# Kernel tuning notes

Hardware: AMD Instinct MI355X
Metric: run time of the kernel (lower is better)

Reference implementation:

```python
"""Hybrid parallel-branch residual block for a chunk-causal streaming encoder (1 layer).

Inputs:
  x       (BATCH, SEQ, D_MODEL) float32  residual stream
  c       (BATCH, D_MODEL)      float32  per-sequence conditioning vector
  weights stacked with a leading DEPTH axis (see setup_inputs)
Output:
  y       (BATCH, SEQ, D_MODEL) float32

Per layer:
  mod = silu(c) @ W_ada + b_ada -> (shift, scale, gate) for the mixer and FFN sub-layers
  h   = RMSNorm(x) * (1 + scale_mix) + shift_mix
  one combined projection h @ W_in -> [conv-in | B | C | Q | K | V | gate_A | gate_B]
  branch A: y_A = W_outA( B * causal_dwconv3( C * u ) )
  branch B: differential attention, ALiBi bias, block-causal chunk mask,
            A = softmax(Q1 K1^T + bias) - lambda * softmax(Q2 K2^T + bias), per-head RMSNorm
  merged = sigmoid(gate_A) * y_A + sigmoid(gate_B) * y_B ; x += gate_mix * (merged @ W_out)
  x += gate_ffn * SwiGLU( RMSNorm(x) * (1 + scale_ffn) + shift_ffn )
Final RMSNorm.
"""
import math
import jax, jax.numpy as jnp
from jax import lax

D_MODEL = 1024
BATCH = 4
SEQ = 8192
DEPTH = 1

CHUNK = 64
Q_BLOCK = 128
CONV_WIDTH = 3
D_CONV = D_MODEL // 2
N_HEADS_DIFF = 4
DH_DIFF = 64
DV_DIFF = 2 * DH_DIFF
D_ATTN = N_HEADS_DIFF * DV_DIFF
D_FF = ((8 * D_MODEL // 3 + 255) // 256) * 256
EPS = 1e-6
NEG_INF = -1e30
COLS_CONV = 3 * D_CONV
COLS_ATTN = 3 * D_ATTN
COLS_GATES = 2 * D_MODEL
D_IN_TOTAL = COLS_CONV + COLS_ATTN + COLS_GATES


def rms_norm(x, g):
    xf = x.astype(jnp.float32)
    y = xf * lax.rsqrt(jnp.mean(xf * xf, axis=-1, keepdims=True) + EPS)
    return y.astype(x.dtype) * g


def alibi_slopes(n_heads):
    return jnp.asarray([2.0 ** (-8.0 * (i + 1) / n_heads) for i in range(n_heads)], dtype=jnp.float32)


def lambda_init_for(layer_idx):
    return 0.8 - 0.6 * math.exp(-0.3 * layer_idx)


def causal_depthwise_conv(u, w):
    S = u.shape[1]
    k = w.shape[0]
    up = jnp.pad(u, ((0, 0), (k - 1, 0), (0, 0)))
    out = up[:, 0:S] * w[0]
    for i in range(1, k):
        out = out + up[:, i:i + S] * w[i]
    return out


def short_conv_branch(u, gb, gc, conv_w, w_out_a):
    z = causal_depthwise_conv(gc * u, conv_w)
    return (gb * z) @ w_out_a


def diff_attention_branch(q, k, v, lam, subln_g, lambda_init, w_out_b):
    Bsz, S = q.shape[0], q.shape[1]
    nblk = S // Q_BLOCK
    scale = 1.0 / math.sqrt(DH_DIFF)
    slopes = alibi_slopes(N_HEADS_DIFF)
    kpos = jnp.arange(S, dtype=jnp.int32)
    kchunk = kpos // CHUNK
    q_blocks = jnp.moveaxis(q.reshape(Bsz, nblk, Q_BLOCK, N_HEADS_DIFF, 2, DH_DIFF), 1, 0)
    qpos_blocks = kpos.reshape(nblk, Q_BLOCK)

    def one_block(args):
        qb, qpos = args
        s = jnp.einsum('bqhcd,bkhcd->bhcqk', qb.astype(jnp.float32), k.astype(jnp.float32)) * scale
        dist = jnp.abs(qpos[:, None] - kpos[None, :]).astype(jnp.float32)
        bias = -slopes[:, None, None] * dist[None]
        allowed = kchunk[None, :] <= (qpos // CHUNK)[:, None]
        s = jnp.where(allowed[None, None, None], s + bias[None, :, None], NEG_INF)
        p = jax.nn.softmax(s, axis=-1)
        a = (p[:, :, 0] - lam * p[:, :, 1]).astype(v.dtype)
        return jnp.einsum('bhqk,bkhe->bqhe', a, v)

    o = lax.map(one_block, (q_blocks, qpos_blocks))
    o = jnp.moveaxis(o, 0, 1).reshape(Bsz, S, N_HEADS_DIFF, DV_DIFF)
    o = rms_norm(o, subln_g) * (1.0 - lambda_init)
    return o.reshape(Bsz, S, D_ATTN) @ w_out_b


def swiglu(h, w_gate, w_up, w_down):
    return (jax.nn.silu(h @ w_gate) * (h @ w_up)) @ w_down


def setup_inputs(seed: int = 0) -> dict:
    key = jax.random.key(seed)
    ks = jax.random.split(key, 24)
    n = jax.random.normal
    L, D = DEPTH, D_MODEL
    return {
        "x": n(ks[0], (BATCH, SEQ, D), jnp.float32),
        "c": n(ks[1], (BATCH, D), jnp.float32),
        "w_ada": n(ks[2], (L, D, 6 * D), jnp.float32) * (0.2 * D ** -0.5),
        "b_ada": n(ks[3], (L, 6 * D), jnp.float32) * 0.02,
        "g_mix": 1.0 + 0.05 * n(ks[4], (L, D), jnp.float32),
        "w_in": n(ks[5], (L, D, D_IN_TOTAL), jnp.float32) * D ** -0.5,
        "conv_w": n(ks[6], (L, CONV_WIDTH, D_CONV), jnp.float32) * CONV_WIDTH ** -0.5,
        "w_out_a": n(ks[7], (L, D_CONV, D), jnp.float32) * D_CONV ** -0.5,
        "lambda_q1": n(ks[8], (L, DH_DIFF), jnp.float32) * 0.1,
        "lambda_k1": n(ks[9], (L, DH_DIFF), jnp.float32) * 0.1,
        "lambda_q2": n(ks[10], (L, DH_DIFF), jnp.float32) * 0.1,
        "lambda_k2": n(ks[11], (L, DH_DIFF), jnp.float32) * 0.1,
        "subln_g": 1.0 + 0.05 * n(ks[12], (L, DV_DIFF), jnp.float32),
        "w_out_b": n(ks[13], (L, D_ATTN, D), jnp.float32) * D_ATTN ** -0.5,
        "w_out": n(ks[14], (L, D, D), jnp.float32) * D ** -0.5,
        "g_ffn": 1.0 + 0.05 * n(ks[15], (L, D), jnp.float32),
        "w_gate": n(ks[16], (L, D, D_FF), jnp.float32) * D ** -0.5,
        "w_up": n(ks[17], (L, D, D_FF), jnp.float32) * D ** -0.5,
        "w_down": n(ks[18], (L, D_FF, D), jnp.float32) * D_FF ** -0.5,
        "g_final": 1.0 + 0.05 * n(ks[19], (D,), jnp.float32),
    }


def reference(x, c, w_ada, b_ada, g_mix, w_in, conv_w, w_out_a, lambda_q1, lambda_k1,
              lambda_q2, lambda_k2, subln_g, w_out_b, w_out, g_ffn, w_gate, w_up, w_down,
              g_final):
    Bsz, S, D = x.shape
    for l in range(DEPTH):
        lambda_init = lambda_init_for(l + 1)
        mod = jax.nn.silu(c) @ w_ada[l] + b_ada[l]
        sh_m, sc_m, gt_m, sh_f, sc_f, gt_f = [m[:, None, :] for m in jnp.split(mod, 6, axis=-1)]

        h = rms_norm(x, g_mix[l]) * (1.0 + sc_m) + sh_m
        proj = h @ w_in[l]
        p_conv = proj[..., :COLS_CONV]
        p_attn = proj[..., COLS_CONV:COLS_CONV + COLS_ATTN]
        p_gate = proj[..., COLS_CONV + COLS_ATTN:]

        u, gb, gc = jnp.split(p_conv, 3, axis=-1)
        y_a = short_conv_branch(u, gb, gc, conv_w[l], w_out_a[l])

        q, k, v = jnp.split(p_attn, 3, axis=-1)
        q = q.reshape(Bsz, S, N_HEADS_DIFF, 2, DH_DIFF)
        k = k.reshape(Bsz, S, N_HEADS_DIFF, 2, DH_DIFF)
        v = v.reshape(Bsz, S, N_HEADS_DIFF, DV_DIFF)
        lam = (jnp.exp(jnp.sum(lambda_q1[l].astype(jnp.float32) * lambda_k1[l].astype(jnp.float32)))
               - jnp.exp(jnp.sum(lambda_q2[l].astype(jnp.float32) * lambda_k2[l].astype(jnp.float32)))
               + lambda_init)
        y_b = diff_attention_branch(q, k, v, lam, subln_g[l], lambda_init, w_out_b[l])

        g_a, g_b = jnp.split(p_gate, 2, axis=-1)
        merged = jax.nn.sigmoid(g_a) * y_a + jax.nn.sigmoid(g_b) * y_b
        x = x + gt_m * (merged @ w_out[l])

        h2 = rms_norm(x, g_ffn[l]) * (1.0 + sc_f) + sh_f
        x = x + gt_f * swiglu(h2, w_gate[l], w_up[l], w_down[l])
    return rms_norm(x, g_final)
```

## Files before the change

kernel.hip:

```cpp
#include <hip/hip_runtime.h>
#include <hip/hip_cooperative_groups.h>
#include <cstdio>
#include <cstdint>
namespace cg = cooperative_groups;

#define LAS __attribute__((address_space(3)))
typedef unsigned short bf16_t;
typedef short bf16x8 __attribute__((ext_vector_type(8)));
typedef float f32x4 __attribute__((ext_vector_type(4)));
typedef float f32x2 __attribute__((ext_vector_type(2)));
typedef float f32x16 __attribute__((ext_vector_type(16)));
typedef unsigned u32x4 __attribute__((ext_vector_type(4)));
typedef unsigned u32x2 __attribute__((ext_vector_type(2)));
typedef __bf16 bf16x2_t __attribute__((ext_vector_type(2)));
typedef _Float16 h16x4 __attribute__((ext_vector_type(4)));

constexpr int BATCH = 4, SEQ = 8192, DM = 1024, M = BATCH * SEQ;
constexpr int DIN = 5120, NP = 4608  , DC = 512, DA = 512, FF = 2816, NGU = 2 * FF;
constexpr int NHEAD = 4;
constexpr float EPS = 1e-6f;
constexpr float LOG2E = 1.4426950408889634f;
constexpr float QSCALE = 0.125f * LOG2E;
constexpr int PC_U = 0, PC_GB = 512, PC_GC = 1024, PC_Q = 1536, PC_K = 2048, PC_GA = 2560, PC_GBT = 3584;
constexpr int PP = 2560;

constexpr size_t MiB = 1u << 20;
constexpr size_t WS_MOD = 1 * MiB;
constexpr size_t WS_WIN = 2 * MiB;
constexpr size_t WS_WOA = 12 * MiB;
constexpr size_t WS_WOB = 13 * MiB;
constexpr size_t WS_WOUT = 14 * MiB;
constexpr size_t WS_WGU = 16 * MiB;
constexpr size_t WS_WD = 27 * MiB;
constexpr size_t WS_RSS = 34 * MiB;
constexpr size_t WS_XN = 40 * MiB;
constexpr size_t WS_PROJ = 104 * MiB;
constexpr int VTP = M + 64;
constexpr size_t WS_VT = 392 * MiB;
constexpr size_t WS_CONVA = 425 * MiB;
constexpr size_t WS_ATTNO = 457 * MiB;
constexpr size_t WS_END = 489 * MiB;

constexpr int CW_QUEUE = 8192, CW_NRM = 8320, CW_CNT1 = 16384, CW_CNT2 = 20480;
constexpr int LDS_BYTES = 147456;
constexpr int NTHREADS = 512;

#define LOG2E_ 1.4426950408889634f
__device__ __forceinline__ unsigned cvtpk(float lo, float hi) { f32x2 v = {lo, hi}; bf16x2_t b = __builtin_convertvector(v, bf16x2_t); return __builtin_bit_cast(unsigned, b); }
__device__ __forceinline__ float bf_lo(unsigned w) { return __uint_as_float(w << 16); }
__device__ __forceinline__ float bf_hi(unsigned w) { return __uint_as_float(w & 0xffff0000u); }
__device__ __forceinline__ float sigmoid_f(float v) { return __builtin_amdgcn_rcpf(1.f + __builtin_amdgcn_exp2f(-LOG2E_ * v)); }
__device__ __forceinline__ float silu_f(float v) { return v * __builtin_amdgcn_rcpf(1.f + __builtin_amdgcn_exp2f(-LOG2E_ * v)); }
__device__ __forceinline__ float wave_sum(float v) {
#pragma unroll
    for (int o = 1; o < 64; o <<= 1) v += __shfl_xor(v, o);
    return v;
}

namespace pg8 {
constexpr int BM = 256, BK = 64, HALF = 128, HTB = HALF * BK * 2, STAGE_BYTES = 8 * HTB, NXCD = 8, WGM = 8;
__host__ __device__ __forceinline__ int lds_byte(int r, int c) { const int st = (r >> 4) * 2 + (c >> 5), rr = r & 15, cc = c & 31, ob = rr * 64 + cc * 2; return st * 1024 + (ob ^ (((ob >> 9) & 1) << 5)); }
__host__ __device__ __forceinline__ void stage_rc(int b, int& R, int& C) { const int st = b / 1024, sb = b % 1024, swz = sb ^ (((sb >> 9) & 1) << 5); R = (st >> 1) * 16 + swz / 64; C = (st & 1) * 32 + (swz % 64) / 2; }
__host__ __device__ __forceinline__ int perm32(int rho) { const int n = rho >> 4, i = rho & 15; return 8 * (i >> 2) + 4 * n + (i & 3); }

struct Unit { int pm, pn, kind; };
struct Gemm { const bf16_t* A; const bf16_t* Bt; int M, N, K; const bf16_t* A1 = nullptr; const bf16_t* Bt1 = nullptr; };

struct StaticOrder {
    int nM, nN, nwg, G, c;
    __host__ __device__ void init(int M_, int N_, int G_, int c_) { nM = M_ / BM; nN = N_ / BM; nwg = nM * nN; G = G_; c = c_; }
    __host__ __device__ bool next(int i, Unit& u) const {
        const long L = (long)i * G + c; if (L >= nwg) return false;
        int wgid = (int)L; { const int q = nwg / NXCD, r = nwg % NXCD, xcd = wgid % NXCD, off = wgid / NXCD; wgid = (xcd < r ? xcd * (q + 1) : r * (q + 1) + (xcd - r) * q) + off; }
        const int nig = WGM * nN, gid = wgid / nig, fm = gid * WGM, gsz = (nM - fm) < WGM ? (nM - fm) : WGM;
        u.pm = fm + ((wgid % nig) % gsz); u.pn = (wgid % nig) / gsz; u.kind = 0; return true;
    }
    __device__ __forceinline__ void a_ready(const Unit&) const {}
    __device__ __forceinline__ void done(const Unit&) const {}
};

struct ChainOrder {
    StaticOrder base;
    __host__ __device__ void init(int M_, int N_, int G_, int c_) { base.init(M_, N_, G_, c_); }
    __host__ __device__ bool next(int i, Unit& u) const { if (!base.next(i >> 1, u)) return false; u.kind = i & 1; return true; }
    __device__ __forceinline__ void a_ready(const Unit&) const {}
    __device__ __forceinline__ void done(const Unit&) const {}
};


template <bool TRACK> struct EpiStore {
    static constexpr bool PERM = true, AFTER_DRAIN = false, CHAIN = false;
    bf16_t* O; int ldc; int qt0, qt1, kt1; float qscale; unsigned* nrm;
    unsigned char* GQ = nullptr; int gt0 = 1 << 30;
    __device__ __forceinline__ void operator()(const f32x4 (&acc)[2][2][4][2], const Unit& u, int wr, int wc, int fr, int fq) const {
        const int row0 = u.pm * BM + wr * 64 + fr, col0 = u.pn * BM + wc * 32 + 8 * fq;
        if (u.pn >= gt0) {
            const int gc0 = (u.pn - gt0) * BM + wc * 32 + 8 * fq;
#pragma unroll
            for (int ai = 0; ai < 2; ++ai)
#pragma unroll
                for (int m = 0; m < 4; ++m) { unsigned char* rowp = GQ + (size_t)(row0 + ai * HALF + m * 16) * 2048 + gc0;
#pragma unroll
                    for (int bj = 0; bj < 2; ++bj) { unsigned wlo = 0u, whi = 0u;
#pragma unroll
                        for (int j = 0; j < 4; ++j) {
                            const float s0 = sigmoid_f(acc[ai][bj][m][0][j]) * 255.f, s1 = sigmoid_f(acc[ai][bj][m][1][j]) * 255.f;
                            const unsigned q0 = (unsigned)__builtin_fmaxf(__builtin_rintf(s0), 1.f), q1 = (unsigned)__builtin_fmaxf(__builtin_rintf(s1), 1.f);
                            wlo |= q0 << (8 * j); whi |= q1 << (8 * j); }
                        *(u32x2*)(rowp + bj * HALF) = (u32x2){wlo, whi}; } }
            return;
        }
        const bool isq = (u.pn >= qt0 && u.pn < qt1), isk = (u.pn >= qt1 && u.pn < kt1);
        const float sc = isq ? qscale : 1.f;
        float rmax = 0.f;
#pragma unroll
        for (int ai = 0; ai < 2; ++ai)
#pragma unroll
            for (int m = 0; m < 4; ++m) { bf16_t* rowp = O + (size_t)(row0 + ai * HALF + m * 16) * ldc + col0;
#pragma unroll
                for (int bj = 0; bj < 2; ++bj) { const f32x4 v0 = acc[ai][bj][m][0] * sc, v1 = acc[ai][bj][m][1] * sc;
                    u32x4 w; w.x = cvtpk(v0[0], v0[1]); w.y = cvtpk(v0[2], v0[3]); w.z = cvtpk(v1[0], v1[1]); w.w = cvtpk(v1[2], v1[3]);
                    *(u32x4*)(rowp + bj * HALF) = w;
                    if (TRACK && (isq || isk)) { float q = (v0[0] * v0[0] + v0[1] * v0[1]) + (v0[2] * v0[2] + v0[3] * v0[3]) + (v1[0] * v1[0] + v1[1] * v1[1]) + (v1[2] * v1[2] + v1[3] * v1[3]);
                        q += __shfl_xor(q, 16); q += __shfl_xor(q, 32); rmax = __builtin_fmaxf(rmax, q); } } }
        if (TRACK && (isq || isk)) {
#pragma unroll
            for (int o = 1; o < 16; o <<= 1) rmax = __builtin_fmaxf(rmax, __shfl_xor(rmax, o));
            if (fr == 0 && fq == 0) (void)__hip_atomic_fetch_max(nrm + (isk ? 64 : 0), __float_as_uint(rmax), __ATOMIC_RELAXED, __HIP_MEMORY_SCOPE_AGENT);
        }
    }
};
struct EpiMixChain {
    static constexpr bool PERM = true, AFTER_DRAIN = false, CHAIN = true;
    const unsigned char* GQ; bf16_t* T;
    __device__ __forceinline__ void operator()(f32x4 (&acc)[2][2][4][2], const Unit& u, int wr, int wc, int fr, int fq) const {
        const int row0 = u.pm * BM + wr * 64 + fr, col0 = u.pn * BM + wc * 32 + 8 * fq;
        if (u.kind == 0) {
#pragma unroll
            for (int ai = 0; ai < 2; ++ai)
#pragma unroll
                for (int m = 0; m < 4; ++m) { const unsigned char* gp = GQ + (size_t)(row0 + ai * HALF + m * 16) * 2048 + col0;
#pragma unroll
                    for (int bj = 0; bj < 2; ++bj) {
                        const u32x2 qa = *(const u32x2*)(gp + bj * HALF), qb = *(const u32x2*)(gp + 1024 + bj * HALF);
#pragma unroll
                        for (int j = 0; j < 4; ++j) {
                            const float r0 = (float)((qa.x >> (8 * j)) & 0xffu) * __builtin_amdgcn_rcpf((float)((qb.x >> (8 * j)) & 0xffu));
                            const float r1 = (float)((qa.y >> (8 * j)) & 0xffu) * __builtin_amdgcn_rcpf((float)((qb.y >> (8 * j)) & 0xffu));
                            acc[ai][bj][m][0][j] *= r0; acc[ai][bj][m][1][j] *= r1; } }
                    if (m == 3) asm volatile("" ::: "memory"); }
        } else {
#pragma unroll
            for (int ai = 0; ai < 2; ++ai)
#pragma unroll
                for (int m = 0; m < 4; ++m) { const size_t row = (size_t)(row0 + ai * HALF + m * 16);
#pragma unroll
                    for (int bj = 0; bj < 2; ++bj) {
                        const u32x2 qb = *(const u32x2*)(GQ + row * 2048 + 1024 + col0 + bj * HALF);
                        const f32x4 a0 = acc[ai][bj][m][0], a1 = acc[ai][bj][m][1];
                        float f0[4], f1[4];
#pragma unroll
                        for (int j = 0; j < 4; ++j) { f0[j] = (float)((qb.x >> (8 * j)) & 0xffu) * (1.f / 255.f) * a0[j]; f1[j] = (float)((qb.y >> (8 * j)) & 0xffu) * (1.f / 255.f) * a1[j]; }
                        u32x4 w; w.x = cvtpk(f0[0], f0[1]); w.y = cvtpk(f0[2], f0[3]); w.z = cvtpk(f1[0], f1[1]); w.w = cvtpk(f1[2], f1[3]);
                        *(u32x4*)(T + row * DM + col0 + bj * HALF) = w; }
                    if (m == 3) asm volatile("" ::: "memory"); }
        }
    }
};
struct EpiRes {
    static constexpr bool PERM = false, AFTER_DRAIN = false, CHAIN = false;
    const float* base; float* out; const float* gate;
    __device__ __forceinline__ void operator()(const f32x4 (&acc)[2][2][4][2], const Unit& u, int wr, int wc, int fr, int fq) const {
        const int col0 = u.pn * BM + wc * 32 + 4 * fq; const int b = (u.pm * BM) / SEQ;
        f32x4 gv[2][2];
#pragma unroll
        for (int bj = 0; bj < 2; ++bj)
#pragma unroll
            for (int n = 0; n < 2; ++n) gv[bj][n] = *(const f32x4*)(gate + (size_t)b * 6144 + col0 + bj * HALF + n * 16);
#pragma unroll
        for (int ai = 0; ai < 2; ++ai)
#pragma unroll
            for (int m = 0; m < 4; ++m) { const size_t off = (size_t)(u.pm * BM + ai * HALF + wr * 64 + m * 16 + fr) * DM + col0;
#pragma unroll
                for (int bj = 0; bj < 2; ++bj)
#pragma unroll
                    for (int n = 0; n < 2; ++n) { const f32x4 bs = *(const f32x4*)(base + off + bj * HALF + n * 16);
                        *(f32x4*)(out + off + bj * HALF + n * 16) = bs + gv[bj][n] * acc[ai][bj][m][n]; } }
    }
};
template <int MODE> struct EpiResNorm {
    static constexpr bool PERM = false, AFTER_DRAIN = false, CHAIN = false;
    const float* base; float* out; const float* gate; const float* gn; const float* sc; const float* sh; bf16_t* H2; float* rss; unsigned* cnt; _Float16* x1h;
    __device__ __forceinline__ void operator()(f32x4 (&acc)[2][2][4][2], const Unit& u, int wr, int wc, int fr, int fq) const {
        const int col0 = u.pn * BM + wc * 32 + 4 * fq; const int b = (u.pm * BM) / SEQ;
        const int rowb = u.pm * BM + wr * 64 + fr;
        {
            f32x4 gv[2][2];
#pragma unroll
            for (int bj = 0; bj < 2; ++bj)
#pragma unroll
                for (int n = 0; n < 2; ++n) gv[bj][n] = *(const f32x4*)(gate + (size_t)b * 6144 + col0 + bj * HALF + n * 16);
            if constexpr (MODE == 1) {
                float rsum[2][4];
#pragma unroll
                for (int q = 0; q < 4; ++q) { const int ai = q >> 1, m0 = 2 * (q & 1);
                    h16x4 pre[2][2][2];
#pragma unroll
                    for (int mm = 0; mm < 2; ++mm) { const size_t off = (size_t)(rowb + ai * HALF + (m0 + mm) * 16) * DM + col0;
#pragma unroll
                        for (int bj = 0; bj < 2; ++bj)
#pragma unroll
                            for (int n = 0; n < 2; ++n) pre[mm][bj][n] = *(const h16x4*)(x1h + off + bj * HALF + n * 16); }
#pragma unroll
                    for (int mm = 0; mm < 2; ++mm) { const int m = m0 + mm; float s = 0.f;
#pragma unroll
                        for (int bj = 0; bj < 2; ++bj)
#pragma unroll
                            for (int n = 0; n < 2; ++n) { const f32x4 v = __builtin_convertvector(pre[mm][bj][n], f32x4) + gv[bj][n] * acc[ai][bj][m][n]; acc[ai][bj][m][n] = v;
                                s += (v[0] * v[0] + v[1] * v[1]) + (v[2] * v[2] + v[3] * v[3]); }
                        s += __shfl_xor(s, 16); s += __shfl_xor(s, 32); rsum[ai][m] = s; }
                    asm volatile("" ::: "memory"); }
                if (fq == 0) {
#pragma unroll
                    for (int ai = 0; ai < 2; ++ai)
#pragma unroll
                        for (int m = 0; m < 4; ++m) (void)__hip_atomic_fetch_add(rss + rowb + ai * HALF + m * 16, rsum[ai][m], __ATOMIC_RELAXED, __HIP_MEMORY_SCOPE_AGENT);
                }
            } else {
#pragma unroll
            for (int ai = 0; ai < 2; ++ai)
#pragma unroll
                for (int m = 0; m < 4; ++m) { const int row = rowb + ai * HALF + m * 16; const size_t off = (size_t)row * DM + col0; float s = 0.f;
#pragma unroll
                    for (int bj = 0; bj < 2; ++bj)
#pragma unroll
                        for (int n = 0; n < 2; ++n) { f32x4 bs; if (MODE == 0) bs = *(const f32x4*)(base + off + bj * HALF + n * 16); else bs = __builtin_convertvector(*(const h16x4*)(x1h + off + bj * HALF + n * 16), f32x4);
                            const f32x4 v = bs + gv[bj][n] * acc[ai][bj][m][n];
                            acc[ai][bj][m][n] = v; if (MODE == 0) *(h16x4*)(x1h + off + bj * HALF + n * 16) = __builtin_convertvector(v, h16x4);
                            s += (v[0] * v[0] + v[1] * v[1]) + (v[2] * v[2] + v[3] * v[3]); }
                    s += __shfl_xor(s, 16); s += __shfl_xor(s, 32);
                    if (fq == 0) (void)__hip_atomic_fetch_add(rss + row, s, __ATOMIC_RELAXED, __HIP_MEMORY_SCOPE_AGENT); }
        }
            }
        asm volatile("s_waitcnt vmcnt(0)" ::: "memory");
        if (fr == 0 && fq == 0) {
            unsigned* cp = cnt + 16 * u.pm;
            (void)__hip_atomic_fetch_add(cp, 1u, __ATOMIC_RELAXED, __HIP_MEMORY_SCOPE_AGENT);
            unsigned sp = 0;
            while (__hip_atomic_load(cp, __ATOMIC_RELAXED, __HIP_MEMORY_SCOPE_AGENT) < 32u) { __builtin_amdgcn_s_sleep(2); if (++sp > (1u << 22)) break; }
        }
        asm volatile("" ::: "memory");
        f32x4 gf[2][2], scv[2][2], shv[2][2];
#pragma unroll
        for (int bj = 0; bj < 2; ++bj)
#pragma unroll
            for (int n = 0; n < 2; ++n) { gf[bj][n] = *(const f32x4*)(gn + col0 + bj * HALF + n * 16);
                if (MODE == 0) { scv[bj][n] = *(const f32x4*)(sc + (size_t)b * 6144 + col0 + bj * HALF + n * 16); shv[bj][n] = *(const f32x4*)(sh + (size_t)b * 6144 + col0 + bj * HALF + n * 16);
                    gf[bj][n] = gf[bj][n] * (scv[bj][n] + 1.f); } }
        float rsv[2][4];
#pragma unroll
        for (int ai = 0; ai < 2; ++ai)
#pragma unroll
            for (int m = 0; m < 4; ++m) rsv[ai][m] = __hip_atomic_load(rss + rowb + ai * HALF + m * 16, __ATOMIC_RELAXED, __HIP_MEMORY_SCOPE_AGENT);
#pragma unroll
        for (int ai = 0; ai < 2; ++ai)
#pragma unroll
            for (int m = 0; m < 4; ++m) { const int row = rowb + ai * HALF + m * 16; const size_t off = (size_t)row * DM + col0;
                const float rstd = __builtin_amdgcn_rsqf(rsv[ai][m] * (1.f / DM) + EPS);
#pragma unroll
                for (int bj = 0; bj < 2; ++bj)
#pragma unroll
                    for (int n = 0; n < 2; ++n) {
                        if (MODE == 0) { const f32x4 hv = acc[ai][bj][m][n] * rstd * gf[bj][n] + shv[bj][n];
                            u32x2 o; o.x = cvtpk(hv[0], hv[1]); o.y = cvtpk(hv[2], hv[3]); *(u32x2*)(H2 + off + bj * HALF + n * 16) = o; }
                        else *(f32x4*)(out + off + bj * HALF + n * 16) = acc[ai][bj][m][n] * rstd * gf[bj][n]; } }
    }
};
struct EpiSwiglu {
    static constexpr bool PERM = true, AFTER_DRAIN = false, CHAIN = false;
    bf16_t* H;
    __device__ __forceinline__ void operator()(const f32x4 (&acc)[2][2][4][2], const Unit& u, int wr, int wc, int fr, int fq) const {
        const int row0 = u.pm * BM + wr * 64 + fr, col0 = u.pn * HALF + wc * 32 + 8 * fq;
#pragma unroll
        for (int ai = 0; ai < 2; ++ai)
#pragma unroll
            for (int m = 0; m < 4; ++m) { bf16_t* rowp = H + (size_t)(row0 + ai * HALF + m * 16) * FF + col0;
                const f32x4 g0 = acc[ai][0][m][0], g1 = acc[ai][0][m][1], u0 = acc[ai][1][m][0], u1 = acc[ai][1][m][1];
                u32x4 w; w.x = cvtpk(silu_f(g0[0]) * u0[0], silu_f(g0[1]) * u0[1]); w.y = cvtpk(silu_f(g0[2]) * u0[2], silu_f(g0[3]) * u0[3]);
                w.z = cvtpk(silu_f(g1[0]) * u1[0], silu_f(g1[1]) * u1[1]); w.w = cvtpk(silu_f(g1[2]) * u1[2], silu_f(g1[3]) * u1[3]);
                *(u32x4*)rowp = w; }
    }
};

template <class Epi, class Sched, bool ALIGN_EPI = false, bool SP2 = false>
__device__ __forceinline__ void gemm_phase(LAS unsigned char* lds, const Gemm g, const Sched& S, const Epi& E) {
    int tid = threadIdx.x; asm volatile("" : "+v"(tid));
    const int wid = __builtin_amdgcn_readfirstlane(tid >> 6), lane = tid & 63, wr = wid >> 2, wc = wid & 3, fr = lane & 15, fq = lane >> 4;
    const int K = g.K, nt = K / BK;
    unsigned voffA[2], voffB[2];
#pragma unroll
    for (int i = 0; i < 2; ++i) { int R, C; stage_rc(tid * 16 + i * 8192, R, C); const int Rb = Epi::PERM ? ((R & ~31) + perm32(R & 31)) : R;
        voffA[i] = (unsigned)(R * K + C) * 2u; voffB[i] = (unsigned)(Rb * K + C) * 2u; }
    const size_t kstep = (size_t)(BK * 2);
    const size_t hstep = (size_t)HALF * K * 2;
    const size_t tstep = 2 * hstep;
    const unsigned ldsw = (unsigned)wid * 1024u;
    const int aoff = lds_byte(wr * 64 + fr, fq * 8), boff = lds_byte(wc * 32 + fr, fq * 8);
#define PG8_SA(b, h) (((b) * 2 + (h)) * HTB)
#define PG8_SB(b, h) ((4 + (b) * 2 + (h)) * HTB)
#define PG8_STAGE(bufoff, gbase, voff) do { _Pragma("unroll") for (int _i = 0; _i < 2; ++_i) \
        __builtin_amdgcn_global_load_lds((const unsigned*)((const char*)(gbase) + (voff)[_i]), (LAS unsigned*)(lds + (bufoff) + ldsw + _i * 8192), 16, 0, 0); } while (0)
#define PG8_LDA(dst, b, h) do { _Pragma("unroll") for (int m = 0; m < 4; ++m) _Pragma("unroll") for (int k = 0; k < 2; ++k) dst[m][k] = *(const LAS bf16x8*)(lds + PG8_SA(b, h) + aoff + m * 2048 + k * 1024); } while (0)
#define PG8_LDB(dst, b, h) do { _Pragma("unroll") for (int n = 0; n < 2; ++n) _Pragma("unroll") for (int k = 0; k < 2; ++k) dst[n][k] = *(const LAS bf16x8*)(lds + PG8_SB(b, h) + boff + n * 2048 + k * 1024); } while (0)
#define PG8_MMA(ai, bj, At, Bt) do { __builtin_amdgcn_s_setprio(1); _Pragma("unroll") for (int m = 0; m < 4; ++m) _Pragma("unroll") for (int n = 0; n < 2; ++n) _Pragma("unroll") for (int k = 0; k < 2; ++k) \
        acc[ai][bj][m][n] = __builtin_amdgcn_mfma_f32_16x16x32_bf16(Bt[n][k], At[m][k], acc[ai][bj][m][n], 0, 0, 0); __builtin_amdgcn_s_setprio(0); } while (0)
#define PG8_WAIT_V(n) asm volatile("s_waitcnt vmcnt(" #n ")" ::: "memory")
#define PG8_WAIT_L(n) asm volatile("s_waitcnt lgkmcnt(" #n ")" ::: "memory")
#define PG8_BAR __builtin_amdgcn_s_barrier()
#define PG8_SCHED __builtin_amdgcn_sched_barrier(0)
    Unit cur, nxt; int ui = 0;
    if (!S.next(0, cur)) return;
    f32x4 acc[2][2][4][2];
#pragma unroll
    for (int a = 0; a < 2; ++a)
#pragma unroll
        for (int b = 0; b < 2; ++b)
#pragma unroll
            for (int m = 0; m < 4; ++m)
#pragma unroll
                for (int n = 0; n < 2; ++n) acc[a][b][m][n] = (f32x4){0.f, 0.f, 0.f, 0.f};
    bf16x8 At[4][2], B0[2][2], B1[2][2];
    const char* cA = (const char*)(cur.kind ? g.A1 : g.A) + (size_t)cur.pm * tstep; const char* cB = (const char*)(cur.kind ? g.Bt1 : g.Bt) + (size_t)cur.pn * tstep;
    S.a_ready(cur);
    if constexpr (SP2) {
        PG8_STAGE(PG8_SB(0, 0), cB, voffB); PG8_STAGE(PG8_SB(0, 1), cB + hstep, voffB); PG8_STAGE(PG8_SA(0, 0), cA, voffA); PG8_STAGE(PG8_SA(0, 1), cA + hstep, voffA);
        if (wr == 1) PG8_BAR;
        PG8_WAIT_V(2); PG8_BAR;
        PG8_STAGE(PG8_SB(1, 0), cB + kstep, voffB); PG8_STAGE(PG8_SA(1, 0), cA + kstep, voffA); PG8_STAGE(PG8_SB(1, 1), cB + hstep + kstep, voffB);
        PG8_WAIT_V(6); PG8_BAR;
    } else {
        PG8_STAGE(PG8_SB(0, 0), cB, voffB); PG8_STAGE(PG8_SA(0, 0), cA, voffA); PG8_STAGE(PG8_SB(0, 1), cB + hstep, voffB); PG8_STAGE(PG8_SA(0, 1), cA + hstep, voffA);
        if (wr == 1) PG8_BAR;
        PG8_WAIT_V(4); PG8_BAR;
        PG8_STAGE(PG8_SB(1, 0), cB + kstep, voffB); PG8_STAGE(PG8_SA(1, 0), cA + kstep, voffA); PG8_STAGE(PG8_SB(1, 1), cB + hstep + kstep, voffB);
        PG8_WAIT_V(6); PG8_BAR;
    }
    for (;;) {
        const bool has_next = S.next(ui + 1, nxt);
        const char* nA = has_next ? (const char*)(nxt.kind ? g.A1 : g.A) + (size_t)nxt.pm * tstep : cA; const char* nB = has_next ? (const char*)(nxt.kind ? g.Bt1 : g.Bt) + (size_t)nxt.pn * tstep : cB;
        for (int t = 0; t < nt; t += 2) {
            const bool last = (t == nt - 2);
// ... 309 lines not shown
#pragma unroll
      for (int bl = 0; bl < 4; ++bl)
#pragma unroll
          for (int i = 0; i < 16; ++i) o[bl][i] *= inv; }
    LAS float* X = (LAS float*)lds;
    if (c == 1) {
#pragma unroll
        for (int bl = 0; bl < 4; ++bl)
#pragma unroll
            for (int i = 0; i < 16; ++i) X[(wq * 64 + bl * 16 + i) * 64 + lane] = o[bl][i];
    }
    __syncthreads();
    if (c == 0) {
        float ss = 0.f;
#pragma unroll
        for (int bl = 0; bl < 4; ++bl)
#pragma unroll
            for (int i = 0; i < 16; ++i) { const float d = o[bl][i] - lam * X[(wq * 64 + bl * 16 + i) * 64 + lane]; o[bl][i] = d; ss += d * d; }
        ss += __shfl_xor(ss, 32);
        const float rstd = __builtin_amdgcn_rsqf(ss * (1.f / 128.f) + EPS) * outscale;
        const LAS float* gl = (const LAS float*)(lds + AT_G);
        bf16_t* op = ATTNO + (size_t)(tok0 + q0 + 32 * wq + r) * DA + h * 128 + 4 * hh;
#pragma unroll
        for (int bl = 0; bl < 4; ++bl)
#pragma unroll
            for (int g = 0; g < 4; ++g) { const int dv = 32 * bl + 8 * g;
                const f32x4 gg = *(const LAS f32x4*)(gl + dv + 4 * hh);
                u32x2 wv; wv.x = cvtpk(o[bl][4 * g] * rstd * gg[0], o[bl][4 * g + 1] * rstd * gg[1]); wv.y = cvtpk(o[bl][4 * g + 2] * rstd * gg[2], o[bl][4 * g + 3] * rstd * gg[3]);
                *(u32x2*)(op + dv) = wv; }
    }
    __syncthreads();
}

__global__ void __launch_bounds__(NTHREADS, 2) fwd_megakernel(Args a) {
    extern __shared__ __attribute__((aligned(16))) unsigned char lds_raw[];
    LAS unsigned char* lds = (LAS unsigned char*)lds_raw;
    cg::grid_group grid = cg::this_grid();
    const int tid = threadIdx.x, lane = tid & 63, wave = __builtin_amdgcn_readfirstlane(tid >> 6);
    const int G = gridDim.x, bx = blockIdx.x;
    const int vcu = (G % 8 == 0) ? (bx % 8) * (G / 8) + bx / 8 : bx;
    const int gw = vcu * 8 + wave, NGW = G * 8;
    unsigned char* ws = a.ws;
    float* MOD = (float*)(ws + WS_MOD); unsigned* CTL = (unsigned*)ws;
    bf16_t* WIN = (bf16_t*)(ws + WS_WIN); bf16_t* WOA = (bf16_t*)(ws + WS_WOA); bf16_t* WOB = (bf16_t*)(ws + WS_WOB); bf16_t* WOUT = (bf16_t*)(ws + WS_WOUT);
    bf16_t* WGU = (bf16_t*)(ws + WS_WGU); bf16_t* WD = (bf16_t*)(ws + WS_WD);
    bf16_t* XN = (bf16_t*)(ws + WS_XN); bf16_t* PROJ = (bf16_t*)(ws + WS_PROJ); bf16_t* HFF = (bf16_t*)(ws + WS_PROJ);
    unsigned char* GQ = ws + WS_PROJ + 160 * MiB;
    bf16_t* VT = (bf16_t*)(ws + WS_VT); bf16_t* CONVA = (bf16_t*)(ws + WS_CONVA); bf16_t* ATTNO = (bf16_t*)(ws + WS_ATTNO);
    volatile LAS unsigned* BST = (volatile LAS unsigned*)(lds + LDS_BYTES - 64);
    if (tid < 16) BST[tid] = 0u;
    __syncthreads();
    const XcdBarrier gbar = xcd_barrier_post((unsigned*)ws, BST);
    if (a.out == nullptr) grid.sync();
#define GRID_BARRIER() xcd_barrier(gbar)

    if (bx < 96) {
        LAS float* sil = (LAS float*)lds;
        LAS float* red = (LAS float*)(lds + 16384);
        const int kbase = 128 * wave;
#pragma unroll
        for (int bb = 0; bb < 4; ++bb)
#pragma unroll
            for (int j = 0; j < 2; ++j) sil[(wave * 4 + bb) * 128 + lane + 64 * j] = silu_f(a.c[bb * DM + kbase + lane + 64 * j]);
        asm volatile("s_waitcnt lgkmcnt(0)" ::: "memory");
        const int n = bx * 64 + lane;
        float ac0 = 0.f, ac1 = 0.f, ac2 = 0.f, ac3 = 0.f;
#pragma unroll 8
        for (int kk = 0; kk < 128; ++kk) { const float wv = a.w_ada[(size_t)(kbase + kk) * 6144 + n];
            ac0 += sil[(wave * 4 + 0) * 128 + kk] * wv; ac1 += sil[(wave * 4 + 1) * 128 + kk] * wv; ac2 += sil[(wave * 4 + 2) * 128 + kk] * wv; ac3 += sil[(wave * 4 + 3) * 128 + kk] * wv; }
        red[(wave * 4 + 0) * 64 + lane] = ac0; red[(wave * 4 + 1) * 64 + lane] = ac1; red[(wave * 4 + 2) * 64 + lane] = ac2; red[(wave * 4 + 3) * 64 + lane] = ac3;
        __syncthreads();
        if (wave < 4) { float s = a.b_ada[n];
#pragma unroll
            for (int w2 = 0; w2 < 8; ++w2) s += red[(w2 * 4 + wave) * 64 + lane];
            MOD[wave * 6144 + n] = s; }
        __syncthreads();
    }
    { float* RSSz = (float*)(ws + WS_RSS); for (int i = bx * NTHREADS + tid; i < 2 * M; i += G * NTHREADS) RSSz[i] = 0.f; }
    constexpr int I_IN = 16 * 160, I_OA = 8 * 32, I_OB = 8 * 32, I_OUT = 16 * 32, I_G = 16 * 88, I_U = 16 * 88, I_D = 44 * 32;
    constexpr int NITEMS = I_IN + I_OA + I_OB + I_OUT + I_G + I_U + I_D;
    {
        LAS float* scr = (LAS float*)(lds + wave * 16384);
        for (int it = gw; it < I_IN; it += NGW) {
            const int kb = it / 160, nb = it % 160, n0 = 32 * nb; const int dr = (n0 < 2560) ? n0 : (n0 < 3072 ? 4608 + (n0 - 2560) : n0 - 512);
            transpose_item(a.w_in, DM, DIN, WIN, 64 * kb, n0, dr, scr, lane);
        }
    }
    GRID_BARRIER();

    for (int m = gw; m < M; m += NGW) {
        const int bb = m / SEQ; const float* xr = a.x + (size_t)m * DM; const float* md = MOD + bb * 6144;
        f32x4 v[4]; float ss = 0.f;
#pragma unroll
        for (int j = 0; j < 4; ++j) { v[j] = *(const f32x4*)(xr + 4 * lane + 256 * j); ss += (v[j].x * v[j].x + v[j].y * v[j].y) + (v[j].z * v[j].z + v[j].w * v[j].w); }
        const float rstd = __builtin_amdgcn_rsqf(wave_sum(ss) * (1.f / DM) + EPS);
#pragma unroll
        for (int j = 0; j < 4; ++j) { const int k = 4 * lane + 256 * j;
            const f32x4 gm = *(const f32x4*)(a.g_mix + k), sc = *(const f32x4*)(md + 1024 + k), sh = *(const f32x4*)(md + k);
            const f32x4 hv = v[j] * rstd * gm * (sc + 1.f) + sh;
            u32x2 o; o.x = cvtpk(hv.x, hv.y); o.y = cvtpk(hv.z, hv.w); *(u32x2*)(XN + (size_t)m * DM + k) = o; }
    }
    GRID_BARRIER();

    {
        pg8::Gemm g{XN, WIN, M, NP, DM}; pg8::StaticOrder S; S.init(M, NP, G, bx);
        pg8::EpiStore<true> E{PROJ, PP, PC_Q / 256, PC_K / 256, PC_GA / 256, QSCALE, CTL + CW_NRM, GQ, PC_GA / 256};
        pg8::gemm_phase<pg8::EpiStore<true>, pg8::StaticOrder, true, true>(lds, g, S, E);
    }
    {
        pg8::Gemm g{WIN + (size_t)NP * DM, XN, 512, M, DM}; pg8::StaticOrder S; S.init(512, M, G, bx);
        pg8::EpiStore<false> E{VT, VTP, 0, 0, 0, 1.f, nullptr};
        pg8::gemm_phase<pg8::EpiStore<false>, pg8::StaticOrder, true, true>(lds, g, S, E);
    }
    GRID_BARRIER();

    {
        const float lambda_init = 0.8f - 0.6f * expf(-0.3f);
        const float d1 = wave_sum(a.lq1[lane] * a.lk1[lane]), d2 = wave_sum(a.lq2[lane] * a.lk2[lane]);
        const float lam = expf(d1) - expf(d2) + lambda_init;
        if (tid < 128) ((LAS float*)(lds + AT_G))[tid] = a.subln_g[tid];
        __syncthreads();
        const float nq = __uint_as_float(__hip_atomic_load(CTL + CW_NRM, __ATOMIC_RELAXED, __HIP_MEMORY_SCOPE_AGENT));
        const float nk = __uint_as_float(__hip_atomic_load(CTL + CW_NRM + 64, __ATOMIC_RELAXED, __HIP_MEMORY_SCOPE_AGENT));
        const float smax2 = 2.f * sqrtf(nq * nk) * 1.02f;
        LAS int* qslot = (LAS int*)(lds + AT_G + 1024);
        bool side_done = false;
        for (;;) {
            if (tid == 0) *qslot = (int)__hip_atomic_fetch_add(CTL + CW_QUEUE, 1u, __ATOMIC_RELAXED, __HIP_MEMORY_SCOPE_AGENT);
            __syncthreads();
            const int idx = __builtin_amdgcn_readfirstlane(*qslot);
            __syncthreads();
            if (idx < 1024) {
                int b, h, qb;
                if (idx < 512) { qb = 63 - (idx >> 3); b = (idx & 7) >> 1; h = 2 + (idx & 1); }
                else if (idx < 768) { const int r2 = idx - 512; qb = 63 - (r2 >> 2); b = r2 & 3; h = 1; }
                else { const int r2 = idx - 768; qb = 63 - (r2 >> 2); b = r2 & 3; h = 0; }
                const float slope2 = exp2f(-2.f * (float)(h + 1)) * LOG2E;
                attn_unit(lds, PROJ, VT, ATTNO, b, h, qb, lam, slope2, 1.f - lambda_init, (2.f * smax2 + 150.f) / slope2);
            }
            if (!side_done) {
                side_done = true;
                { LAS float* scr = (LAS float*)(lds + wave * 8704);
                  for (int it = I_IN + gw; it < NITEMS; it += NGW) {
                    int rI = it - I_IN;
                    if (rI < I_OA) { const int kb = rI / 32, nb = rI % 32; transpose_item(a.w_out_a, DC, DM, WOA, 64 * kb, 32 * nb, 32 * nb, scr, lane); continue; } rI -= I_OA;
                    if (rI < I_OB) { const int kb = rI / 32, nb = rI % 32; transpose_item(a.w_out_b, DA, DM, WOB, 64 * kb, 32 * nb, 32 * nb, scr, lane); continue; } rI -= I_OB;
                    if (rI < I_OUT) { const int kb = rI / 32, nb = rI % 32; transpose_item(a.w_out, DM, DM, WOUT, 64 * kb, 32 * nb, 32 * nb, scr, lane); continue; } rI -= I_OUT;
                    if (rI < I_G) { const int kb = rI / 88, nb = rI % 88, n0 = 32 * nb; transpose_item(a.w_gate, DM, FF, WGU, 64 * kb, n0, 256 * (n0 / 128) + (n0 % 128), scr, lane); continue; } rI -= I_G;
                    if (rI < I_U) { const int kb = rI / 88, nb = rI % 88, n0 = 32 * nb; transpose_item(a.w_up, DM, FF, WGU, 64 * kb, n0, 256 * (n0 / 128) + 128 + (n0 % 128), scr, lane); continue; } rI -= I_U;
                    { const int kb = rI / 32, nb = rI % 32; transpose_item(a.w_down, FF, DM, WD, 64 * kb, 32 * nb, 32 * nb, scr, lane); }
                  } }
    for (int item = bx * NTHREADS + tid; item < (M / 16) * 64; item += G * NTHREADS) {
        const int cgp = item & 63, strip = item >> 6, t0 = strip * 16, ch = cgp * 8;
        float w0[8], w1[8], w2[8], am1[8], am2[8];
#pragma unroll
        for (int j = 0; j < 8; ++j) { w0[j] = a.conv_w[ch + j]; w1[j] = a.conv_w[DC + ch + j]; w2[j] = a.conv_w[2 * DC + ch + j]; am1[j] = 0.f; am2[j] = 0.f; }
        if ((t0 % SEQ) != 0) {
            const bf16_t* p1 = PROJ + (size_t)(t0 - 1) * PP + ch; const bf16_t* p2 = PROJ + (size_t)(t0 - 2) * PP + ch;
            const u32x4 u1 = *(const u32x4*)(p1 + PC_U), c1 = *(const u32x4*)(p1 + PC_GC), u2 = *(const u32x4*)(p2 + PC_U), c2 = *(const u32x4*)(p2 + PC_GC);
#pragma unroll
            for (int j = 0; j < 4; ++j) { am1[2 * j] = bf_lo(u1[j]) * bf_lo(c1[j]); am1[2 * j + 1] = bf_hi(u1[j]) * bf_hi(c1[j]); am2[2 * j] = bf_lo(u2[j]) * bf_lo(c2[j]); am2[2 * j + 1] = bf_hi(u2[j]) * bf_hi(c2[j]); }
        }
#pragma unroll 4
        for (int tt = 0; tt < 16; ++tt) {
            const bf16_t* p = PROJ + (size_t)(t0 + tt) * PP + ch;
            const u32x4 uu = *(const u32x4*)(p + PC_U), gbv = *(const u32x4*)(p + PC_GB), gcv = *(const u32x4*)(p + PC_GC);
            float av[8], ov[8];
#pragma unroll
            for (int j = 0; j < 4; ++j) { av[2 * j] = bf_lo(uu[j]) * bf_lo(gcv[j]); av[2 * j + 1] = bf_hi(uu[j]) * bf_hi(gcv[j]); }
#pragma unroll
            for (int j = 0; j < 8; ++j) { const float z = w0[j] * am2[j] + w1[j] * am1[j] + w2[j] * av[j]; const float gbf = (j & 1) ? bf_hi(gbv[j >> 1]) : bf_lo(gbv[j >> 1]); ov[j] = gbf * z; am2[j] = am1[j]; am1[j] = av[j]; }
            u32x4 o; o.x = cvtpk(ov[0], ov[1]); o.y = cvtpk(ov[2], ov[3]); o.z = cvtpk(ov[4], ov[5]); o.w = cvtpk(ov[6], ov[7]);
            *(u32x4*)(CONVA + (size_t)(t0 + tt) * DC + ch) = o;
        }
    }
                __syncthreads();
            }
            if (idx >= 1024) break;
        }
    }
    GRID_BARRIER();

    {
        pg8::Gemm g{CONVA, WOA, M, DM, DC, ATTNO, WOB}; pg8::ChainOrder S; S.init(M, DM, G, bx);
        pg8::EpiMixChain E{GQ, XN};
        pg8::gemm_phase<pg8::EpiMixChain, pg8::ChainOrder, true, true>(lds, g, S, E);
    }
    GRID_BARRIER();

    _Float16* X1H = (_Float16*)(ws + WS_PROJ + 176 * MiB);
    bf16_t* H2 = (bf16_t*)(ws + WS_CONVA);
    float* RSS = (float*)(ws + WS_RSS);
    {
        pg8::Gemm g{XN, WOUT, M, DM, DM}; pg8::StaticOrder S; S.init(M, DM, G, bx);
        pg8::EpiResNorm<0> E{a.x, a.out, MOD + 2048, a.g_ffn, MOD + 4096, MOD + 3072, H2, RSS, CTL + CW_CNT1, X1H};
        pg8::gemm_phase<pg8::EpiResNorm<0>, pg8::StaticOrder, true, true>(lds, g, S, E);
    }
    GRID_BARRIER();

    {
        pg8::Gemm g{H2, WGU, M, NGU, DM}; pg8::StaticOrder S; S.init(M, NGU, G, bx);
        pg8::EpiSwiglu E{HFF};
        pg8::gemm_phase<pg8::EpiSwiglu, pg8::StaticOrder, true, true>(lds, g, S, E);
    }
    GRID_BARRIER();

    {
        pg8::Gemm g{HFF, WD, M, DM, FF}; pg8::StaticOrder S; S.init(M, DM, G, bx);
        pg8::EpiResNorm<1> E{nullptr, a.out, MOD + 5120, a.g_final, nullptr, nullptr, nullptr, RSS + M, CTL + CW_CNT2, X1H};
        pg8::gemm_phase<pg8::EpiResNorm<1>, pg8::StaticOrder, true, true>(lds, g, S, E);
    }
}

extern "C" void kernel_launch(void* const* d_in, const int* in_sizes, int n_in, void* d_out, int out_size, void* d_ws, size_t ws_size, hipStream_t stream) {
    static int grid = 0;
    if (grid == 0) {
        if (n_in != 20 || in_sizes[0] != M * DM || out_size != M * DM || ws_size < WS_END) {
            fprintf(stderr, "kernel_launch: unexpected shapes (n_in %d, in0 %d, out %d, ws %zu)\n", n_in, n_in > 0 ? in_sizes[0] : -1, out_size, ws_size); grid = -1; return; }
        int dev = 0, cus = 0, per_cu = 0;
        (void)hipGetDevice(&dev); (void)hipDeviceGetAttribute(&cus, hipDeviceAttributeMultiprocessorCount, dev);
        if (hipFuncSetAttribute((const void*)fwd_megakernel, hipFuncAttributeMaxDynamicSharedMemorySize, LDS_BYTES) != hipSuccess) { fprintf(stderr, "kernel_launch: hipFuncSetAttribute failed\n"); grid = -1; return; }
        if (hipOccupancyMaxActiveBlocksPerMultiprocessor(&per_cu, (const void*)fwd_megakernel, NTHREADS, LDS_BYTES) != hipSuccess || per_cu < 1) { fprintf(stderr, "kernel_launch: occupancy query failed (%d)\n", per_cu); per_cu = 1; }
        (void)hipGetLastError();
        grid = cus * per_cu;
    }
    if (grid < 0) return;
    Args a{};
    a.x = (const float*)d_in[0]; a.c = (const float*)d_in[1]; a.w_ada = (const float*)d_in[2]; a.b_ada = (const float*)d_in[3]; a.g_mix = (const float*)d_in[4];
    a.w_in = (const float*)d_in[5]; a.conv_w = (const float*)d_in[6]; a.w_out_a = (const float*)d_in[7]; a.lq1 = (const float*)d_in[8]; a.lk1 = (const float*)d_in[9];
    a.lq2 = (const float*)d_in[10]; a.lk2 = (const float*)d_in[11]; a.subln_g = (const float*)d_in[12]; a.w_out_b = (const float*)d_in[13]; a.w_out = (const float*)d_in[14];
    a.g_ffn = (const float*)d_in[15]; a.w_gate = (const float*)d_in[16]; a.w_up = (const float*)d_in[17]; a.w_down = (const float*)d_in[18]; a.g_final = (const float*)d_in[19];
    a.out = (float*)d_out; a.ws = (unsigned char*)d_ws;
    (void)hipMemsetAsync(d_ws, 0, 131072, stream);
    void* args[] = {&a};
    hipError_t e = hipLaunchCooperativeKernel((const void*)fwd_megakernel, dim3(grid), dim3(NTHREADS), args, LDS_BYTES, stream);
    if (e != hipSuccess) fprintf(stderr, "kernel_launch: cooperative launch failed: %s (grid %d)\n", hipGetErrorString(e), grid);
}
```

Before: 1.451 ms.

## Fuse C*u product into projection GEMM epilogue and simplify residual-norm epilogue

```diff
diff --git a/kernel.hip b/kernel.hip
--- a/kernel.hip
+++ b/kernel.hip
@@ -21,7 +21,7 @@
 constexpr float EPS = 1e-6f;
 constexpr float LOG2E = 1.4426950408889634f;
 constexpr float QSCALE = 0.125f * LOG2E;
-constexpr int PC_U = 0, PC_GB = 512, PC_GC = 1024, PC_Q = 1536, PC_K = 2048, PC_GA = 2560, PC_GBT = 3584;
+constexpr int PC_U = 0, PC_GB = 1024, PC_Q = 1536, PC_K = 2048, PC_GA = 2560, PC_GBT = 3584;
 constexpr int PP = 2560;
 
 constexpr size_t MiB = 1u << 20;
@@ -91,9 +91,19 @@
 template <bool TRACK> struct EpiStore {
     static constexpr bool PERM = true, AFTER_DRAIN = false, CHAIN = false;
     bf16_t* O; int ldc; int qt0, qt1, kt1; float qscale; unsigned* nrm;
-    unsigned char* GQ = nullptr; int gt0 = 1 << 30;
+    unsigned char* GQ = nullptr; int gt0 = 1 << 30; int ug1 = 0;
     __device__ __forceinline__ void operator()(const f32x4 (&acc)[2][2][4][2], const Unit& u, int wr, int wc, int fr, int fq) const {
         const int row0 = u.pm * BM + wr * 64 + fr, col0 = u.pn * BM + wc * 32 + 8 * fq;
+        if (u.pn < ug1) {
+            const int ac0 = u.pn * HALF + wc * 32 + 8 * fq;
+#pragma unroll
+            for (int ai = 0; ai < 2; ++ai)
+#pragma unroll
+                for (int m = 0; m < 4; ++m) { const f32x4 p0 = acc[ai][0][m][0] * acc[ai][1][m][0], p1 = acc[ai][0][m][1] * acc[ai][1][m][1];
+                    u32x4 w; w.x = cvtpk(p0[0], p0[1]); w.y = cvtpk(p0[2], p0[3]); w.z = cvtpk(p1[0], p1[1]); w.w = cvtpk(p1[2], p1[3]);
+                    *(u32x4*)(O + (size_t)(row0 + ai * HALF + m * 16) * ldc + ac0) = w; }
+            return;
+        }
         if (u.pn >= gt0) {
             const int gc0 = (u.pn - gt0) * BM + wc * 32 + 8 * fq;
 #pragma unroll
@@ -200,33 +210,6 @@
             for (int bj = 0; bj < 2; ++bj)
 #pragma unroll
                 for (int n = 0; n < 2; ++n) gv[bj][n] = *(const f32x4*)(gate + (size_t)b * 6144 + col0 + bj * HALF + n * 16);
-            if constexpr (MODE == 1) {
-                float rsum[2][4];
-#pragma unroll
-                for (int q = 0; q < 4; ++q) { const int ai = q >> 1, m0 = 2 * (q & 1);
-                    h16x4 pre[2][2][2];
-#pragma unroll
-                    for (int mm = 0; mm < 2; ++mm) { const size_t off = (size_t)(rowb + ai * HALF + (m0 + mm) * 16) * DM + col0;
-#pragma unroll
-                        for (int bj = 0; bj < 2; ++bj)
-#pragma unroll
-                            for (int n = 0; n < 2; ++n) pre[mm][bj][n] = *(const h16x4*)(x1h + off + bj * HALF + n * 16); }
-#pragma unroll
-                    for (int mm = 0; mm < 2; ++mm) { const int m = m0 + mm; float s = 0.f;
-#pragma unroll
-                        for (int bj = 0; bj < 2; ++bj)
-#pragma unroll
-                            for (int n = 0; n < 2; ++n) { const f32x4 v = __builtin_convertvector(pre[mm][bj][n], f32x4) + gv[bj][n] * acc[ai][bj][m][n]; acc[ai][bj][m][n] = v;
-                                s += (v[0] * v[0] + v[1] * v[1]) + (v[2] * v[2] + v[3] * v[3]); }
-                        s += __shfl_xor(s, 16); s += __shfl_xor(s, 32); rsum[ai][m] = s; }
-                    asm volatile("" ::: "memory"); }
-                if (fq == 0) {
-#pragma unroll
-                    for (int ai = 0; ai < 2; ++ai)
-#pragma unroll
-                        for (int m = 0; m < 4; ++m) (void)__hip_atomic_fetch_add(rss + rowb + ai * HALF + m * 16, rsum[ai][m], __ATOMIC_RELAXED, __HIP_MEMORY_SCOPE_AGENT);
-                }
-            } else {
 #pragma unroll
             for (int ai = 0; ai < 2; ++ai)
 #pragma unroll
@@ -241,7 +224,6 @@
                     s += __shfl_xor(s, 16); s += __shfl_xor(s, 32);
                     if (fq == 0) (void)__hip_atomic_fetch_add(rss + row, s, __ATOMIC_RELAXED, __HIP_MEMORY_SCOPE_AGENT); }
         }
-            }
         asm volatile("s_waitcnt vmcnt(0)" ::: "memory");
         if (fr == 0 && fq == 0) {
             unsigned* cp = cnt + 16 * u.pm;
@@ -257,16 +239,12 @@
             for (int n = 0; n < 2; ++n) { gf[bj][n] = *(const f32x4*)(gn + col0 + bj * HALF + n * 16);
                 if (MODE == 0) { scv[bj][n] = *(const f32x4*)(sc + (size_t)b * 6144 + col0 + bj * HALF + n * 16); shv[bj][n] = *(const f32x4*)(sh + (size_t)b * 6144 + col0 + bj * HALF + n * 16);
                     gf[bj][n] = gf[bj][n] * (scv[bj][n] + 1.f); } }
-        float rsv[2][4];
 #pragma unroll
         for (int ai = 0; ai < 2; ++ai)
 #pragma unroll
-            for (int m = 0; m < 4; ++m) rsv[ai][m] = __hip_atomic_load(rss + rowb + ai * HALF + m * 16, __ATOMIC_RELAXED, __HIP_MEMORY_SCOPE_AGENT);
-#pragma unroll
-        for (int ai = 0; ai < 2; ++ai)
-#pragma unroll
             for (int m = 0; m < 4; ++m) { const int row = rowb + ai * HALF + m * 16; const size_t off = (size_t)row * DM + col0;
-                const float rstd = __builtin_amdgcn_rsqf(rsv[ai][m] * (1.f / DM) + EPS);
+                const float rs = __hip_atomic_load(rss + row, __ATOMIC_RELAXED, __HIP_MEMORY_SCOPE_AGENT);
+                const float rstd = __builtin_amdgcn_rsqf(rs * (1.f / DM) + EPS);
 #pragma unroll
                 for (int bj = 0; bj < 2; ++bj)
 #pragma unroll
@@ -742,7 +720,8 @@
     {
         LAS float* scr = (LAS float*)(lds + wave * 16384);
         for (int it = gw; it < I_IN; it += NGW) {
-            const int kb = it / 160, nb = it % 160, n0 = 32 * nb; const int dr = (n0 < 2560) ? n0 : (n0 < 3072 ? 4608 + (n0 - 2560) : n0 - 512);
+            const int kb = it / 160, nb = it % 160, n0 = 32 * nb; const int dr = (n0 < 512) ? 256 * (n0 / 128) + (n0 % 128) : (n0 < 1024) ? 1024 + (n0 - 512) : (n0 < 1536) ? 256 * ((n0 - 1024) / 128) + 128 + ((n0 - 1024) % 128)
+                         : (n0 < 2560) ? n0 : (n0 < 3072 ? 4608 + (n0 - 2560) : n0 - 512);
             transpose_item(a.w_in, DM, DIN, WIN, 64 * kb, n0, dr, scr, lane);
         }
     }
@@ -764,7 +743,7 @@
 
     {
         pg8::Gemm g{XN, WIN, M, NP, DM}; pg8::StaticOrder S; S.init(M, NP, G, bx);
-        pg8::EpiStore<true> E{PROJ, PP, PC_Q / 256, PC_K / 256, PC_GA / 256, QSCALE, CTL + CW_NRM, GQ, PC_GA / 256};
+        pg8::EpiStore<true> E{PROJ, PP, PC_Q / 256, PC_K / 256, PC_GA / 256, QSCALE, CTL + CW_NRM, GQ, PC_GA / 256, 4};
         pg8::gemm_phase<pg8::EpiStore<true>, pg8::StaticOrder, true, true>(lds, g, S, E);
     }
     {
@@ -817,17 +796,17 @@
         for (int j = 0; j < 8; ++j) { w0[j] = a.conv_w[ch + j]; w1[j] = a.conv_w[DC + ch + j]; w2[j] = a.conv_w[2 * DC + ch + j]; am1[j] = 0.f; am2[j] = 0.f; }
         if ((t0 % SEQ) != 0) {
             const bf16_t* p1 = PROJ + (size_t)(t0 - 1) * PP + ch; const bf16_t* p2 = PROJ + (size_t)(t0 - 2) * PP + ch;
-            const u32x4 u1 = *(const u32x4*)(p1 + PC_U), c1 = *(const u32x4*)(p1 + PC_GC), u2 = *(const u32x4*)(p2 + PC_U), c2 = *(const u32x4*)(p2 + PC_GC);
-#pragma unroll
-            for (int j = 0; j < 4; ++j) { am1[2 * j] = bf_lo(u1[j]) * bf_lo(c1[j]); am1[2 * j + 1] = bf_hi(u1[j]) * bf_hi(c1[j]); am2[2 * j] = bf_lo(u2[j]) * bf_lo(c2[j]); am2[2 * j + 1] = bf_hi(u2[j]) * bf_hi(c2[j]); }
+            const u32x4 u1 = *(const u32x4*)(p1 + PC_U), u2 = *(const u32x4*)(p2 + PC_U);
+#pragma unroll
+            for (int j = 0; j < 4; ++j) { am1[2 * j] = bf_lo(u1[j]); am1[2 * j + 1] = bf_hi(u1[j]); am2[2 * j] = bf_lo(u2[j]); am2[2 * j + 1] = bf_hi(u2[j]); }
         }
 #pragma unroll 4
         for (int tt = 0; tt < 16; ++tt) {
             const bf16_t* p = PROJ + (size_t)(t0 + tt) * PP + ch;
-            const u32x4 uu = *(const u32x4*)(p + PC_U), gbv = *(const u32x4*)(p + PC_GB), gcv = *(const u32x4*)(p + PC_GC);
+            const u32x4 uu = *(const u32x4*)(p + PC_U), gbv = *(const u32x4*)(p + PC_GB);
             float av[8], ov[8];
 #pragma unroll
-            for (int j = 0; j < 4; ++j) { av[2 * j] = bf_lo(uu[j]) * bf_lo(gcv[j]); av[2 * j + 1] = bf_hi(uu[j]) * bf_hi(gcv[j]); }
+            for (int j = 0; j < 4; ++j) { av[2 * j] = bf_lo(uu[j]); av[2 * j + 1] = bf_hi(uu[j]); }
 #pragma unroll
             for (int j = 0; j < 8; ++j) { const float z = w0[j] * am2[j] + w1[j] * am1[j] + w2[j] * av[j]; const float gbf = (j & 1) ? bf_hi(gbv[j >> 1]) : bf_lo(gbv[j >> 1]); ov[j] = gbf * z; am2[j] = am1[j]; am1[j] = av[j]; }
             u32x4 o; o.x = cvtpk(ov[0], ov[1]); o.y = cvtpk(ov[2], ov[3]); o.z = cvtpk(ov[4], ov[5]); o.w = cvtpk(ov[6], ov[7]);
```

After: 1.440 ms. About the same (-0.8%).
